# Kernel optimization log

Measured on AMD Instinct MI355X. Metric: run time of the kernel, lower is better.

Reference implementation:

```python
import math
import jax, jax.numpy as jnp
from jax import lax
import numpy as np

D_MODEL = 2048
BATCH = 2
SEQ = 8192
DEPTH = 1
DEC_BATCH = 32
DEC_SEQ = 16
PAST_LEN = 1024

CHUNK = 64
Q_BLOCK = 128
HEAD_DIM = 128
N_DIFF_HEADS = D_MODEL // (2 * HEAD_DIM)
N_FOX_HEADS = D_MODEL // (2 * HEAD_DIM)
DIFF_QK_DIM = HEAD_DIM // 2
DIFF_W = N_DIFF_HEADS * HEAD_DIM
FOX_W = N_FOX_HEADS * HEAD_DIM
D_FF = 4 * D_MODEL
CONV_WIDTH = 3
REL_BUCKETS = 32
REL_MAX_DIST = 128
N_IN = 3 * DIFF_W + 3 * FOX_W + N_FOX_HEADS + 2 * D_MODEL
EPS = 1e-6
NEG_INF = -1e30


def _rms(x, g):
    xf = x.astype(jnp.float32)
    y = xf * lax.rsqrt(jnp.mean(xf * xf, axis=-1, keepdims=True) + EPS)
    return (y * g.astype(jnp.float32)).astype(x.dtype)


def _t5_bucket(rel):
    nb = REL_BUCKETS // 2
    max_exact = nb // 2
    n = jnp.abs(rel)
    nf = jnp.maximum(n, 1).astype(jnp.float32)
    large = max_exact + (jnp.log(nf / max_exact) / math.log(REL_MAX_DIST / max_exact)
                         * (nb - max_exact)).astype(jnp.int32)
    large = jnp.minimum(large, nb - 1)
    return jnp.where(rel > 0, nb, 0) + jnp.where(n < max_exact, n, large)


def _lambda(lq1, lk1, lq2, lk2, lam_init):
    f = lambda a: a.astype(jnp.float32)
    return jnp.exp(jnp.sum(f(lq1) * f(lk1))) - jnp.exp(jnp.sum(f(lq2) * f(lk2))) + lam_init


def _project(xn, w_in, b_forget):
    B, T, _ = xn.shape
    z = xn @ w_in
    cuts = np.cumsum([DIFF_W, DIFF_W, DIFF_W, FOX_W, FOX_W, FOX_W, N_FOX_HEADS]).tolist()
    qd, kd, vd, qf, kf, vf, fl, gl = jnp.split(z, cuts, axis=-1)
    heads = lambda a: a.reshape(B, T, -1, HEAD_DIM)
    logf = jax.nn.log_sigmoid((fl + b_forget).astype(jnp.float32))
    gates = jax.nn.sigmoid(gl)
    return heads(qd), heads(kd), heads(vd), heads(qf), heads(kf), heads(vf), logf, gates


def _attend(qd, qf, fq, qpos, kd, vd, kf, vf, fk, kpos, rel_table, lam):
    f32 = jnp.float32
    rel = kpos[None, :] - qpos[:, None]
    bias = jnp.transpose(rel_table.astype(f32)[_t5_bucket(rel)], (2, 0, 1))[None]
    chunk_ok = (kpos[None, :] // CHUNK) <= (qpos[:, None] // CHUNK)
    sd = DIFF_QK_DIM ** -0.5
    s1 = jnp.einsum('bqhd,bkhd->bhqk', qd[..., :DIFF_QK_DIM], kd[..., :DIFF_QK_DIM],
                    preferred_element_type=f32) * sd + bias
    s2 = jnp.einsum('bqhd,bkhd->bhqk', qd[..., DIFF_QK_DIM:], kd[..., DIFF_QK_DIM:],
                    preferred_element_type=f32) * sd + bias
    a1 = jax.nn.softmax(jnp.where(chunk_ok, s1, NEG_INF), axis=-1)
    a2 = jax.nn.softmax(jnp.where(chunk_ok, s2, NEG_INF), axis=-1)
    od = jnp.einsum('bhqk,bkhd->bqhd', (a1 - lam * a2).astype(vd.dtype), vd)
    tok_ok = kpos[None, :] <= qpos[:, None]
    decay = jnp.swapaxes(fq, 1, 2)[..., :, None] - jnp.swapaxes(fk, 1, 2)[..., None, :]
    sf = jnp.einsum('bqhd,bkhd->bhqk', qf, kf, preferred_element_type=f32) * HEAD_DIM ** -0.5 + decay
    af = jax.nn.softmax(jnp.where(tok_ok, sf, NEG_INF), axis=-1)
    of = jnp.einsum('bhqk,bkhd->bqhd', af.astype(vf.dtype), vf)
    return od, of


def _prompt_attention(qd, kd, vd, qf, kf, vf, logf, rel_table, lam):
    B, S = qd.shape[:2]
    F = jnp.cumsum(logf, axis=1)
    pos = jnp.arange(S)

    def blk(i):
        qs = i * Q_BLOCK
        sl = lambda a: lax.dynamic_slice_in_dim(a, qs, Q_BLOCK, axis=1)
        return _attend(sl(qd), sl(qf), sl(F), qs + jnp.arange(Q_BLOCK),
                       kd, vd, kf, vf, F, pos, rel_table, lam)

    od, of = lax.map(blk, jnp.arange(S // Q_BLOCK))
    unblock = lambda a: jnp.swapaxes(a, 0, 1).reshape(B, S, a.shape[3], a.shape[4])
    return unblock(od), unblock(of)


def _merge(od, of, gates, subln, lam_init, w_bd, w_bf, w_out):
    B, T = od.shape[:2]
    od = _rms(od, subln) * (1.0 - lam_init)
    yd = od.reshape(B, T, DIFF_W) @ w_bd
    yf = of.reshape(B, T, FOX_W) @ w_bf
    ga, gb = jnp.split(gates, 2, axis=-1)
    return (ga * yd + gb * yf) @ w_out


def _conv_ffn(xn, conv_prev, w_up, conv_w, conv_b, w_down):
    T = xn.shape[1]
    a, b = jnp.split(xn @ w_up, 2, axis=-1)
    a_ext = jnp.concatenate([conv_prev.astype(a.dtype), a], axis=1)
    ac = sum(conv_w[k] * a_ext[:, k:k + T] for k in range(CONV_WIDTH)) + conv_b
    return (jax.nn.gelu(ac, approximate=True) * b) @ w_down, a_ext[:, T:]


def _layer(h, past, rel_table, lam, lam_init, pre1, w_in, b_forget, subln, w_bd, w_bf,
           w_out, post1, pre2, w_up, conv_w, conv_b, w_down, post2):
    B, T, _ = h.shape
    qd, kd, vd, qf, kf, vf, logf, gates = _project(_rms(h, pre1), w_in, b_forget)
    if past is None:
        od, of = _prompt_attention(qd, kd, vd, qf, kf, vf, logf, rel_table, lam)
        conv_prev = jnp.zeros((B, CONV_WIDTH - 1, D_FF), h.dtype)
    else:
        pk, pv, pfk, pfv, plogf, conv_prev = past
        P = pk.shape[1]
        cat = lambda c, n: jnp.concatenate([c.astype(n.dtype), n], axis=1)
        F = jnp.cumsum(jnp.concatenate([plogf.astype(jnp.float32), logf], axis=1), axis=1)
        od, of = _attend(qd, qf, F[:, P:], P + jnp.arange(T), cat(pk, kd), cat(pv, vd),
                         cat(pfk, kf), cat(pfv, vf), F, jnp.arange(P + T), rel_table, lam)
    h = h + _rms(_merge(od, of, gates, subln, lam_init, w_bd, w_bf, w_out), post1)
    ff, conv_state = _conv_ffn(_rms(h, pre2), conv_prev, w_up, conv_w, conv_b, w_down)
    h = h + _rms(ff, post2)
    return h, (kd, vd, kf, vf, logf, conv_state)


def setup_inputs(seed: int = 0) -> dict:
    key = jax.random.key(seed)
    ks = jax.random.split(key, 32)
    nrm = lambda k, shape, s=1.0: s * jax.random.normal(k, shape, jnp.float32)
    gain = lambda k, shape: 1.0 + 0.05 * jax.random.normal(k, shape, jnp.float32)
    return {
        "x_prompt": nrm(ks[0], (BATCH, SEQ, D_MODEL)),
        "x_sample": nrm(ks[1], (DEC_BATCH, DEC_SEQ, D_MODEL)),
        "cache_diff_k": nrm(ks[2], (DEPTH, DEC_BATCH, PAST_LEN, N_DIFF_HEADS, HEAD_DIM)),
        "cache_diff_v": nrm(ks[3], (DEPTH, DEC_BATCH, PAST_LEN, N_DIFF_HEADS, HEAD_DIM)),
        "cache_fox_k": nrm(ks[4], (DEPTH, DEC_BATCH, PAST_LEN, N_FOX_HEADS, HEAD_DIM)),
        "cache_fox_v": nrm(ks[5], (DEPTH, DEC_BATCH, PAST_LEN, N_FOX_HEADS, HEAD_DIM)),
        "cache_fox_logf": jax.nn.log_sigmoid(nrm(ks[6], (DEPTH, DEC_BATCH, PAST_LEN, N_FOX_HEADS))),
        "state_ffn_conv": nrm(ks[7], (DEPTH, DEC_BATCH, CONV_WIDTH - 1, D_FF)),
        "rel_table": nrm(ks[8], (REL_BUCKETS, N_DIFF_HEADS), 0.5),
        "pre_norm1": gain(ks[9], (DEPTH, D_MODEL)),
        "w_in": nrm(ks[10], (DEPTH, D_MODEL, N_IN), D_MODEL ** -0.5),
        "b_forget": nrm(ks[11], (DEPTH, N_FOX_HEADS), 0.1),
        "lam_q1": nrm(ks[12], (DEPTH, DIFF_QK_DIM), 0.1),
        "lam_k1": nrm(ks[13], (DEPTH, DIFF_QK_DIM), 0.1),
        "lam_q2": nrm(ks[14], (DEPTH, DIFF_QK_DIM), 0.1),
        "lam_k2": nrm(ks[15], (DEPTH, DIFF_QK_DIM), 0.1),
        "diff_subln": gain(ks[16], (DEPTH, HEAD_DIM)),
        "w_branch_diff": nrm(ks[17], (DEPTH, DIFF_W, D_MODEL), DIFF_W ** -0.5),
        "w_branch_fox": nrm(ks[18], (DEPTH, FOX_W, D_MODEL), FOX_W ** -0.5),
        "w_out": nrm(ks[19], (DEPTH, D_MODEL, D_MODEL), D_MODEL ** -0.5),
        "post_norm1": gain(ks[20], (DEPTH, D_MODEL)),
        "pre_norm2": gain(ks[21], (DEPTH, D_MODEL)),
        "w_up": nrm(ks[22], (DEPTH, D_MODEL, 2 * D_FF), D_MODEL ** -0.5),
        "conv_w": nrm(ks[23], (DEPTH, CONV_WIDTH, D_FF), CONV_WIDTH ** -0.5),
        "conv_b": nrm(ks[24], (DEPTH, D_FF), 0.01),
        "w_down": nrm(ks[25], (DEPTH, D_FF, D_MODEL), D_FF ** -0.5),
        "post_norm2": gain(ks[26], (DEPTH, D_MODEL)),
    }


def reference(x_prompt, x_sample, cache_diff_k, cache_diff_v, cache_fox_k, cache_fox_v,
              cache_fox_logf, state_ffn_conv, rel_table, pre_norm1, w_in, b_forget,
              lam_q1, lam_k1, lam_q2, lam_k2, diff_subln, w_branch_diff, w_branch_fox,
              w_out, post_norm1, pre_norm2, w_up, conv_w, conv_b, w_down, post_norm2):
    hp, hs = x_prompt, x_sample
    new_p, new_s = [], []
    for l in range(DEPTH):
        lam_init = 0.8 - 0.6 * math.exp(-0.3 * l)
        lam = _lambda(lam_q1[l], lam_k1[l], lam_q2[l], lam_k2[l], lam_init)
        params = (pre_norm1[l], w_in[l], b_forget[l], diff_subln[l], w_branch_diff[l],
                  w_branch_fox[l], w_out[l], post_norm1[l], pre_norm2[l], w_up[l],
                  conv_w[l], conv_b[l], w_down[l], post_norm2[l])
        hp, sp = _layer(hp, None, rel_table, lam, lam_init, *params)
        past = (cache_diff_k[l], cache_diff_v[l], cache_fox_k[l], cache_fox_v[l],
                cache_fox_logf[l], state_ffn_conv[l])
        hs, ss = _layer(hs, past, rel_table, lam, lam_init, *params)
        new_p.append(sp)
        new_s.append(ss)
    st = lambda lst, i: jnp.stack([e[i] for e in lst])
    return (hp, hs,
            st(new_p, 0), st(new_p, 1), st(new_p, 2), st(new_p, 3), st(new_p, 4), st(new_p, 5),
            st(new_s, 0), st(new_s, 1), st(new_s, 2), st(new_s, 3), st(new_s, 4), st(new_s, 5))
```

## Files before the change

kernel.hip:

```cpp
#include <hip/hip_runtime.h>
#include <hip/hip_bf16.h>
#include <hip/hip_cooperative_groups.h>
#include <cstdio>
#include <cstdint>
namespace cg = cooperative_groups;

constexpr int DM = 2048, SEQ = 8192, MP = 16384, MSAMP = 512, MT = 16896, PAST = 1024, DFF = 8192;
constexpr int NIN = 10248, NIN_PAD = 10496;
constexpr float EPS = 1e-6f, LOG2E = 1.4426950408889634f;
constexpr float SC_D = 0.125f * LOG2E, SC_F = 0.08838834764831845f * LOG2E;
constexpr float LAM_INIT = 0.2f;
constexpr size_t O_Y = 0, O_DKP = 34603008, O_DVP = 51380224, O_FKP = 68157440, O_FVP = 84934656, O_LFP = 101711872, O_CVP = 101842944,
                 O_DKS = 101875712, O_DVS = 102400000, O_FKS = 102924288, O_FVS = 103448576, O_LFS = 103972864, O_CVS = 103976960, O_END = 104501248;
constexpr size_t MiB = 1u << 20;
constexpr size_t WS_WT_IN = 0, WS_WT_MRG = 41 * MiB, WS_WT_OUT = 49 * MiB, WS_WT_UP = 57 * MiB, WS_WT_DN = 121 * MiB, WS_XN = 153 * MiB,
                 WS_QKV = 219 * MiB, WS_GATES = 417 * MiB, WS_LOGF = 549 * MiB, WS_ATT = 550 * MiB, WS_T1 = 616 * MiB, WS_G = 682 * MiB,
                 WS_MO = 748 * MiB, WS_HH = 219 * MiB, WS_TAIL = 814 * MiB, WS_HEAD = 819 * MiB, WS_END = 828 * MiB;
constexpr int LDS_BYTES = 155648;
constexpr int MISC_OFF = 155520;
constexpr size_t WS_BAR = 549 * MiB + 800 * 1024, BAR_BYTES = 16384;
constexpr int STG_OFF = 135168;
constexpr int XBUF_OFF = 131072;

#define LAS __attribute__((address_space(3)))
// ... 413 lines not shown
  constexpr int NQ = MODE == 0 ? 4 : 8;
  const int tid = threadIdx.x, wid = tid >> 6, lane = tid & 63, r32 = lane & 31, hi = lane >> 5;
  const long rowbase = (long)b * SEQ;
  const int qg = wid >> 1, map = wid & 1;
  const int qw = MODE == 0 ? 128 * u + 32 * qg : 256 * u + 32 * wid;
  const int NT = MODE == 0 ? 2 * u + 2 : 4 * u + 4;
  const int NTw = MODE == 0 ? 2 * u + 1 + (qg >> 1) : 4 * u + (wid >> 1) + 1;
  const int kcolB = MODE == 0 ? map * 128 : 0;
  const bf16_t* Qb = P.qkv + (size_t)(MODE == 0 ? 0 : 3) * MT * 1024;
  const bf16_t* Kh = P.qkv + (size_t)(MODE == 0 ? 1 : 4) * MT * 1024 + rowbase * 1024 + h * 128;
  const bf16_t* Vh = P.qkv + (size_t)(MODE == 0 ? 2 : 5) * MT * 1024 + rowbase * 1024 + h * 128;
  char* V_lds = lds + OFF_V; char* K_lds = lds + OFF_K;
  float* wsf = (float*)(lds + OFF_WS) + wid * 64; float* li_l = wsf; float* al_l = wsf + 32;
  const float* lut = (const float*)(lds + OFF_LUT); const float* Gl = (const float*)(lds + OFF_G);
  bf16x8 qr[NQ];
  { const bf16_t* Qw = Qb + (rowbase + qw + r32) * 1024 + h * 128 + (MODE == 0 ? map * 64 : 0) + hi * 8;
#pragma unroll
    for (int d0 = 0; d0 < NQ; ++d0) qr[d0] = *(const bf16x8*)(Qw + d0 * 16); }
  const int sr = tid >> 4, sc = (tid & 15) * 8, vst0 = v_st(sr, sc), vst1 = v_st(32 + sr, sc);
  const int vb0 = (int)(uintptr_t)V_lds + v_rd_base(lane);
  bf16x8 vs0, vs1, ks0, ks1;
#define SLOAD(k0) do { vs0 = *(const bf16x8*)(Vh + (long)((k0) + sr) * 1024 + sc); vs1 = *(const bf16x8*)(Vh + (long)((k0) + 32 + sr) * 1024 + sc); \
    ks0 = *(const bf16x8*)(Kh + (long)((k0) + sr) * 1024 + sc); ks1 = *(const bf16x8*)(Kh + (long)((k0) + 32 + sr) * 1024 + sc); } while (0)
#define SWRITE(bb) do { *(bf16x8*)(V_lds + (bb) * SHM_V + vst0) = vs0; *(bf16x8*)(V_lds + (bb) * SHM_V + vst1) = vs1; const int kc = sc * 2; \
    *(bf16x8*)(K_lds + (bb) * SHM_K + KSWZ(sr, kc)) = ks0; *(bf16x8*)(K_lds + (bb) * SHM_K + KSWZ(32 + sr, kc)) = ks1; } while (0)
  float mref = 0.f, l_reg = 0.f; f32x16 o[4], negm;
#pragma unroll
  for (int d = 0; d < 4; ++d) o[d] = f32x16{};
  float b15 = 0.f; if (MODE == 0) b15 = P.rel_table[15 * 8 + h] * LOG2E;
#pragma unroll
  for (int r = 0; r < 16; ++r) negm[r] = b15;
  SLOAD(j0 * 64); SWRITE(j0 & 1); if (j0 + 1 < NT) SLOAD((j0 + 1) * 64);
  __syncthreads();
  for (int j = j0; j < NT; ++j) {
    const int buf = j & 1;
    if (j < NTw) {
      f32x16 p0, p1;
      const bool far = (MODE == 0) && (j * 64 + 63 <= qw - 128);
      if (far) { p0 = negm; p1 = negm; }
      else if (MODE == 0) { const int idx0 = j * 64 - (qw + r32) + 255;
#pragma unroll
        for (int r = 0; r < 16; ++r) { p0[r] = lut[idx0 + crow(r, hi)] - mref; p1[r] = lut[idx0 + 32 + crow(r, hi)] - mref; }
      } else {
#pragma unroll
        for (int r = 0; r < 16; ++r) { p0[r] = Gl[j * 64 + crow(r, hi)] - mref; p1[r] = Gl[j * 64 + 32 + crow(r, hi)] - mref; }
      }
      const char* Ks = K_lds + buf * SHM_K;
#pragma unroll
      for (int d0 = 0; d0 < NQ; ++d0) { const int cb = kcolB + (d0 * 16 + hi * 8) * 2;
        const bf16x8 k0 = *(const bf16x8*)(Ks + KSWZ(r32, cb)); const bf16x8 k1 = *(const bf16x8*)(Ks + KSWZ(32 + r32, cb));
        p0 = __builtin_amdgcn_mfma_f32_32x32x16_bf16(k0, qr[d0], p0, 0, 0, 0);
        p1 = __builtin_amdgcn_mfma_f32_32x32x16_bf16(k1, qr[d0], p1, 0, 0, 0); }
      if (MODE == 1) {
        if (j * 64 + 63 > qw) { const int qq = qw + r32;
#pragma unroll
          for (int r = 0; r < 16; ++r) { const int key = j * 64 + crow(r, hi); if (key > qq) p0[r] = -1e30f; if (key + 32 > qq) p1[r] = -1e30f; }
        }
      }
#define PK4(Pv, BASE, OUT) do { unsigned a0 = cvt_pk_bf16(Pv[BASE + 0], Pv[BASE + 1]), a1 = cvt_pk_bf16(Pv[BASE + 2], Pv[BASE + 3]);   \
    unsigned b0 = cvt_pk_bf16(Pv[BASE + 4], Pv[BASE + 5]), b1 = cvt_pk_bf16(Pv[BASE + 6], Pv[BASE + 7]);                              \
    auto r0 = __builtin_amdgcn_permlane32_swap(a0, b0, false, false); auto r1 = __builtin_amdgcn_permlane32_swap(a1, b1, false, false); \
    u32x4 w = {r0[0], r1[0], r0[1], r1[1]}; OUT = *reinterpret_cast<bf16x8*>(&w); } while (0)
#define SM_HALF(PV, PO, ADJ, PAa, PAb) do { \
      float pm_ = PV[0]; \
      _Pragma("unroll") for (int r = 1; r < 16; ++r) pm_ = fmaxf(pm_, PV[r]); \
      { auto rr = __builtin_amdgcn_permlane32_swap(__float_as_uint(pm_), __float_as_uint(pm_), false, false); pm_ = fmaxf(__uint_as_float(rr[0]), __uint_as_float(rr[1])); } \
      if (__any(pm_ > THR)) { const float dl = fmaxf(pm_, 0.f); mref += dl; \
        _Pragma("unroll") for (int r = 0; r < 16; ++r) { PV[r] -= dl; if (ADJ) PO[r] -= dl; if (MODE == 0) negm[r] -= dl; } \
        const float f = __builtin_amdgcn_exp2f(-dl); l_reg *= f; \
        if (hi == 0) al_l[r32] = f; asm volatile("s_waitcnt lgkmcnt(0)" ::: "memory"); \
        _Pragma("unroll") for (int r = 0; r < 16; ++r) { const float fr_ = al_l[crow(r, hi)]; \
          _Pragma("unroll") for (int d = 0; d < 4; ++d) o[d][r] *= fr_; } } \
      _Pragma("unroll") for (int r = 0; r < 16; ++r) PV[r] = __builtin_amdgcn_exp2f(PV[r]); \
      { float ps = PV[0]; \
        _Pragma("unroll") for (int r = 1; r < 16; ++r) ps += PV[r]; \
        auto rr = __builtin_amdgcn_permlane32_swap(__float_as_uint(ps), __float_as_uint(ps), false, false); l_reg += __uint_as_float(rr[0]) + __uint_as_float(rr[1]); } \
      PK4(PV, 0, PAa); PK4(PV, 8, PAb); } while (0)
      const int vb = vb0 + buf * SHM_V;
      bf16x8 pa0, pa1, pa2, pa3;
      SM_HALF(p0, p1, 1, pa0, pa1);
      pv_ks<0>(o, vb, pa0); pv_ks<1>(o, vb, pa1);
      SM_HALF(p1, p0, 0, pa2, pa3);
      pv_ks<2>(o, vb, pa2); pv_ks<3>(o, vb, pa3);
#undef SM_HALF
#undef PK4
    }
    if (j + 1 < NT) { SWRITE(buf ^ 1); if (j + 2 < NT) SLOAD((j + 2) * 64); }
    __syncthreads();
  }
#undef SLOAD
#undef SWRITE
  if (hi == 0) li_l[r32] = l_reg; asm volatile("s_waitcnt lgkmcnt(0)" ::: "memory");
  float rli[16];
#pragma unroll
  for (int r = 0; r < 16; ++r) rli[r] = __builtin_amdgcn_rcpf(li_l[crow(r, hi)]);
  if (MODE == 1) {
    bf16_t* Ow = P.att + (size_t)(rowbase + qw) * 2048 + 1024 + h * 128 + r32;
#pragma unroll
    for (int r = 0; r < 16; ++r) { const int orow = crow(r, hi);
#pragma unroll
      for (int d0 = 0; d0 < 4; ++d0) Ow[(size_t)orow * 2048 + d0 * 32] = (bf16_t)(cvt_pk_bf16(o[d0][r] * rli[r], 0.f) & 0xffffu); }
  } else {
    float* xo = (float*)(lds + (map ? OFF_XCH : OFF_G)) + qg * (32 * 128);
#pragma unroll
    for (int r = 0; r < 16; ++r) { const int orow = crow(r, hi);
#pragma unroll
      for (int d0 = 0; d0 < 4; ++d0) xo[orow * 128 + d0 * 32 + r32] = o[d0][r] * rli[r]; }
    __syncthreads();
    { const int row = tid >> 2, q4 = tid & 3;
      const float* x1 = (const float*)(lds + OFF_G) + row * 128 + 32 * q4; const float* x2 = (const float*)(lds + OFF_XCH) + row * 128 + 32 * q4;
      f32x4 v[8]; float ss = 0.f;
#pragma unroll
      for (int i = 0; i < 8; ++i) { v[i] = *(const f32x4*)(x1 + 4 * i) - lam * *(const f32x4*)(x2 + 4 * i); ss += (v[i].x * v[i].x + v[i].y * v[i].y) + (v[i].z * v[i].z + v[i].w * v[i].w); }
      ss += __shfl_xor(ss, 1); ss += __shfl_xor(ss, 2);
      const float rs = rsqrtf(ss * (1.f / 128.f) + EPS) * (1.f - LAM_INIT);
      bf16_t* Ow = P.att + (size_t)(rowbase + 128 * u + row) * 2048 + h * 128 + 32 * q4;
#pragma unroll
      for (int i = 0; i < 4; ++i) { const f32x4 s0 = *(const f32x4*)(P.subln + 32 * q4 + 8 * i), s1 = *(const f32x4*)(P.subln + 32 * q4 + 8 * i + 4);
        *(u32x4*)(Ow + 8 * i) = pack8(v[2 * i] * s0 * rs, v[2 * i + 1] * s1 * rs); } }
    __syncthreads();
  }
}

__device__ __forceinline__ int fox_setup(const float* logf, const float* nrm, int b, int h, int q0, char* lds) {
  const int tid = threadIdx.x, wid = tid >> 6, lane = tid & 63;
  float* Gl = (float*)(lds + OFF_G); float* wt = (float*)(lds + OFF_WS);
  const float* src = logf + ((size_t)b * SEQ + (size_t)tid * 16) * 8 + h;
  float loc[16]; float s = 0.f;
#pragma unroll
  for (int i = 0; i < 16; ++i) { s += src[i * 8]; loc[i] = s; }
  float inc = s;
#pragma unroll
  for (int o = 1; o < 64; o <<= 1) { const float t = __shfl_up(inc, o); if (lane >= o) inc += t; }
  __syncthreads();
  if (lane == 63) wt[wid] = inc;
  __syncthreads();
  float off = inc - s;
  for (int w = 0; w < wid; ++w) off += wt[w];
#pragma unroll
  for (int i = 0; i < 16; ++i) Gl[tid * 16 + i] = (off + loc[i]) * LOG2E;
  __syncthreads();
  const float fref = Gl[q0];
  __syncthreads();
#pragma unroll
  for (int i = 0; i < 16; ++i) Gl[tid * 16 + i] = fref - Gl[tid * 16 + i];
  __syncthreads();
  const float* nq = nrm + (b * 8 + h) * 4; const float* nk = nrm + 64 + (b * 8 + h) * 4;
  const float smax = sqrtf((nq[0] + nq[1]) + (nq[2] + nq[3])) * sqrtf((nk[0] + nk[1]) + (nk[2] + nk[3])) * 1.02f;
  const float thr = -(2.f * smax + 64.f);
  int lo = 0, hi = q0 >> 6;
  while (lo < hi) { const int mid = (lo + hi) >> 1; if (Gl[mid * 64 + 63] > thr) hi = mid; else lo = mid + 1; }
  return __builtin_amdgcn_readfirstlane(lo);
}
__device__ __forceinline__ void diff_setup(const float* rel_table, int h, char* lds) {
  float* lut = (float*)(lds + OFF_LUT);
  __syncthreads();
  for (int i = threadIdx.x; i < 320; i += 512) lut[i] = rel_table[t5_bucket(i - 255) * 8 + h] * LOG2E;
  __syncthreads();
}
#undef SBAR
}

namespace smp {
constexpr int SST = 1056;
constexpr int OFF_S1 = 0, OFF_S2 = 67584, OFF_F = 135168, OFF_RED = 67584;
struct SampP { const bf16_t* qkv; const float* logf; const float* ck[2]; const float* cv[2]; const float* clogf; bf16_t* att; const float* rel_table; const float* subln; };

__device__ __forceinline__ bf16x8 ld8f(const float* p) { const f32x4 a = *(const f32x4*)p, b = *(const f32x4*)(p + 4); const u32x4 w = pack8(a, b); return __builtin_bit_cast(bf16x8, w); }

template <int BR>
__device__ __forceinline__ void sample_unit(const SampP& P, int bs, int h, char* lds, float lam) {
  const int tid = threadIdx.x, wid = tid >> 6, lane = tid & 63, l15 = lane & 15, g = lane >> 4;
  float* S1 = (float*)(lds + OFF_S1); float* S2 = (float*)(lds + OFF_S2); float* Fl = (float*)(lds + OFF_F); float* red = (float*)(lds + OFF_RED);
  const size_t qrow = (size_t)MP + bs * 16;
  const bf16_t* Qb = P.qkv + (size_t)(BR == 0 ? 0 : 3) * MT * 1024 + (qrow + l15) * 1024 + h * 128 + 8 * g;
  const bf16_t* Kn = P.qkv + (size_t)(BR == 0 ? 1 : 4) * MT * 1024 + qrow * 1024 + h * 128;
  const bf16_t* Vn = P.qkv + (size_t)(BR == 0 ? 2 : 5) * MT * 1024 + qrow * 1024 + h * 128;
  const float* Kc = P.ck[BR] + ((size_t)bs * PAST * 8 + h) * 128;
  const float* Vc = P.cv[BR] + ((size_t)bs * PAST * 8 + h) * 128;
  bf16x8 qf[4];
#pragma unroll
  for (int s = 0; s < 4; ++s) qf[s] = *(const bf16x8*)(Qb + 32 * s);
  __syncthreads();
  if (BR == 1) {
    if (wid == 0) {
      float loc[17]; float s = 0.f;
#pragma unroll
      for (int i = 0; i < 17; ++i) { const int j = lane * 17 + i; float v = 0.f;
        if (j < PAST) v = P.clogf[((size_t)bs * PAST + j) * 8 + h]; else if (j < PAST + 16) v = P.logf[(qrow + (j - PAST)) * 8 + h];
        s += v; loc[i] = s; }
      float inc = s;
#pragma unroll
      for (int o = 1; o < 64; o <<= 1) { const float t = __shfl_up(inc, o); if (lane >= o) inc += t; }
      const float off = inc - s;
#pragma unroll
      for (int i = 0; i < 17; ++i) { const int j = lane * 17 + i; if (j < PAST + 16) Fl[j] = (off + loc[i]) * LOG2E; }
    }
    __syncthreads();
  }
#define LOADK(KF, kb_) do { if ((kb_) < 64) { const float* kp = Kc + (size_t)(16 * (kb_) + l15) * 1024 + 8 * g; \
      _Pragma("unroll") for (int s = 0; s < 4; ++s) KF[s] = ld8f(kp + 32 * s); } \
    else { const bf16_t* kp = Kn + (size_t)l15 * 1024 + 8 * g; _Pragma("unroll") for (int s = 0; s < 4; ++s) KF[s] = *(const bf16x8*)(kp + 32 * s); } } while (0)
#define SCOREK(KF, kb_) do { const int key0 = 16 * (kb_) + 4 * g; \
    if (BR == 1) { f32x4 a = {0.f, 0.f, 0.f, 0.f}; \
      _Pragma("unroll") for (int s = 0; s < 4; ++s) a = __builtin_amdgcn_mfma_f32_16x16x32_bf16(KF[s], qf[s], a, 0, 0, 0); \
      const float fq = Fl[PAST + l15]; \
      _Pragma("unroll") for (int i = 0; i < 4; ++i) { const int key = key0 + i; a[i] = key > PAST + l15 ? -1e30f : a[i] + (fq - Fl[key]); } \
      *(f32x4*)(S1 + l15 * SST + key0) = a; \
    } else { f32x4 a1 = {0.f, 0.f, 0.f, 0.f}, a2 = {0.f, 0.f, 0.f, 0.f}; \
      a1 = __builtin_amdgcn_mfma_f32_16x16x32_bf16(KF[0], qf[0], a1, 0, 0, 0); a1 = __builtin_amdgcn_mfma_f32_16x16x32_bf16(KF[1], qf[1], a1, 0, 0, 0); \
      a2 = __builtin_amdgcn_mfma_f32_16x16x32_bf16(KF[2], qf[2], a2, 0, 0, 0); a2 = __builtin_amdgcn_mfma_f32_16x16x32_bf16(KF[3], qf[3], a2, 0, 0, 0); \
      _Pragma("unroll") for (int i = 0; i < 4; ++i) { const float bias = P.rel_table[t5_bucket(key0 + i - (PAST + l15)) * 8 + h] * LOG2E; a1[i] += bias; a2[i] += bias; } \
      *(f32x4*)(S1 + l15 * SST + key0) = a1; *(f32x4*)(S2 + l15 * SST + key0) = a2; } } while (0)
  for (int kb = wid; kb < 65; kb += 16) {
    bf16x8 kfa[4], kfb[4]; const bool two = kb + 8 < 65;
    LOADK(kfa, kb); if (two) LOADK(kfb, kb + 8);
    SCOREK(kfa, kb); if (two) SCOREK(kfb, kb + 8);
  }
#undef LOADK
#undef SCOREK
  __syncthreads();
#pragma unroll
  for (int rr = 0; rr < 2; ++rr) { const int q = 2 * wid + rr;
#pragma unroll
    for (int mp = 0; mp < (BR == 0 ? 2 : 1); ++mp) { float* S = (mp == 0 ? S1 : S2) + q * SST;
      float mx = -1e30f; for (int j = lane; j < PAST + 16; j += 64) mx = fmaxf(mx, S[j]);
      mx = wave_max(mx);
      float sm = 0.f; for (int j = lane; j < PAST + 16; j += 64) { const float e = __builtin_amdgcn_exp2f(S[j] - mx); S[j] = e; sm += e; }
      sm = wave_sum(sm); const float inv = 1.f / sm;
      for (int j = lane; j < PAST + 16; j += 64) S[j] *= inv; }
    if (BR == 0) { float* A = S1 + q * SST; const float* Bm = S2 + q * SST; for (int j = lane; j < PAST + 16; j += 64) A[j] -= lam * Bm[j]; }
  }
  __syncthreads();
  { const int hf = lane >> 5, l31 = lane & 31;
    f32x4 acc[16];
#pragma unroll
    for (int q = 0; q < 16; ++q) acc[q] = (f32x4){0.f, 0.f, 0.f, 0.f};
#pragma unroll 1
    for (int k5 = 0; k5 < 5; ++k5) { const int keyb = 130 * wid + 26 * k5 + hf;
      f32x4 v[13];
#pragma unroll
      for (int e = 0; e < 13; ++e) { const int key = keyb + 2 * e;
        if (key < PAST) v[e] = *(const f32x4*)(Vc + (size_t)key * 1024 + 4 * l31);
        else { const u32x2 w = *(const u32x2*)(Vn + (size_t)(key - PAST) * 1024 + 4 * l31); v[e] = (f32x4){bflo(w.x), bfhi(w.x), bflo(w.y), bfhi(w.y)}; } }
#pragma unroll
      for (int e = 0; e < 13; ++e) { const float* sp = S1 + keyb + 2 * e;
#pragma unroll
        for (int q = 0; q < 16; ++q) acc[q] += sp[q * SST] * v[e];
        asm volatile("" ::: "memory"); }
    }
#pragma unroll
    for (int q = 0; q < 16; ++q) {
#pragma unroll
      for (int i = 0; i < 4; ++i) acc[q][i] += __shfl_xor(acc[q][i], 32); }
    __syncthreads();
    if (hf == 0) {
#pragma unroll
      for (int q = 0; q < 16; ++q) *(f32x4*)(red + (wid * 16 + q) * 128 + 4 * l31) = acc[q]; }
  }
  __syncthreads();
  { const int q = tid >> 5, d4 = (tid & 31) * 4; f32x4 o = {0.f, 0.f, 0.f, 0.f};
#pragma unroll
    for (int w = 0; w < 8; ++w) o += *(const f32x4*)(red + (w * 16 + q) * 128 + d4);
    if (BR == 0) { float ss = o[0] * o[0] + o[1] * o[1] + o[2] * o[2] + o[3] * o[3];
#pragma unroll
      for (int s = 1; s < 32; s <<= 1) ss += __shfl_xor(ss, s);
      const float rs = rsqrtf(ss * (1.f / 128.f) + EPS) * (1.f - LAM_INIT); const f32x4 sl = *(const f32x4*)(P.subln + d4); o = o * sl * rs; }
    u32x2 w; w.x = cvt_pk_bf16(o[0], o[1]); w.y = cvt_pk_bf16(o[2], o[3]);
    *(u32x2*)(P.att + (qrow + q) * 2048 + (BR == 0 ? 0 : 1024) + h * 128 + d4) = w; }
}
}

__device__ __forceinline__ int src_col(int mode, int n) {
  if (mode == 0) return n;
  if (mode == 1) return n < 6144 ? n : (n < 10240 ? n + 8 : (n < 10248 ? n - 10240 + 6144 : -1));
  const int pn = n >> 8, j = n & 255; return j < 128 ? pn * 128 + j : DFF + pn * 128 + (j - 128);
}
__device__ __forceinline__ void transpose_item(const float* W, int Nsrc, int mode, bf16_t* WT, int ldwt, int koff, int nblk, LAS float* scr, int item, int lane) {
  const int kb = item / nblk, nb = item % nblk, k0 = 64 * kb, n0 = 32 * nb;
  const int sc = src_col(mode, n0 + (lane & 31));
  float tv[32]; const float* wp = W + (size_t)(k0 + (lane >> 5)) * Nsrc + (sc >= 0 ? sc : 0);
#pragma unroll
  for (int i = 0; i < 32; ++i) tv[i] = __builtin_nontemporal_load(wp + (size_t)(2 * i) * Nsrc);
#pragma unroll
  for (int i = 0; i < 32; ++i) scr[(2 * i + (lane >> 5)) * 33 + (lane & 31)] = sc >= 0 ? tv[i] : 0.f;
  asm volatile("s_waitcnt lgkmcnt(0)" ::: "memory");
  const int c = lane & 7;
#pragma unroll
  for (int j = 0; j < 4; ++j) { const int n = (lane >> 3) + 8 * j; const LAS float* s = scr + (8 * c) * 33 + n;
    u32x4 o; o.x = cvt_pk_bf16(s[0 * 33], s[1 * 33]); o.y = cvt_pk_bf16(s[2 * 33], s[3 * 33]); o.z = cvt_pk_bf16(s[4 * 33], s[5 * 33]); o.w = cvt_pk_bf16(s[6 * 33], s[7 * 33]);
    *(u32x4*)(WT + (size_t)(n0 + n) * ldwt + koff + k0 + 8 * c) = o; }
  asm volatile("s_waitcnt lgkmcnt(0)" ::: "memory");
}

#define XB_TMO      128
#define XB_XCNT(j)  (256  + 64 * (j))
#define XB_XSUB(j)  (1280 + 64 * (j))
#define XB_XGEN(j)  (2304 + 64 * (j))
#define XB_TOP      3328
#define XB_TOPGEN   3392
#define XCD_BAR_WORDS 3456
#define XB_SPIN_CAP (1u << 18)

__device__ __forceinline__ unsigned xb_ld(unsigned* p)              { return __hip_atomic_load(p, __ATOMIC_RELAXED, __HIP_MEMORY_SCOPE_AGENT); }
__device__ __forceinline__ unsigned xb_add(unsigned* p, unsigned v) { return __hip_atomic_fetch_add(p, v, __ATOMIC_RELAXED, __HIP_MEMORY_SCOPE_AGENT); }
__device__ __forceinline__ unsigned xb_xcc_id() { return (unsigned)__builtin_amdgcn_s_getreg((3 << 11) | 20) & 0xFu; }
#define XB_SPIN(cond, bar) do { unsigned _sp = 0; while (cond) { __builtin_amdgcn_s_sleep(1); \
    if ((++_sp & 255u) == 0u) { if (xb_ld(&(bar)[XB_TMO])) break; if (_sp > XB_SPIN_CAP) { atomicAdd(&(bar)[XB_TMO], 1u); break; } } } } while (0)

struct XcdBarrier {
    unsigned* bar; unsigned x;
    volatile LAS unsigned* st;
};

__device__ __forceinline__ XcdBarrier xcd_barrier_post(unsigned* bar, volatile LAS unsigned* st) {
    XcdBarrier b; b.bar = bar; b.x = xb_xcc_id(); b.st = st;
    if (threadIdx.x == 0) (void)xb_add(&bar[XB_XCNT(b.x)], 1u);
    return b;
}
__device__ __forceinline__ void xcd_barrier_complete(unsigned* bar, unsigned x, unsigned& nloc, unsigned& nx) {
    const unsigned G = gridDim.x * gridDim.y * gridDim.z;
    unsigned sum, cnt, mine, sp = 0u;
    for (;;) {
        sum = 0u; cnt = 0u; mine = 0u;
#pragma unroll
        for (unsigned j = 0; j < 16; ++j) { const unsigned c = xb_ld(&bar[XB_XCNT(j)]); sum += c; cnt += (c > 0u) ? 1u : 0u; mine = (j == x) ? c : mine; }
        if (sum == G) break;
        __builtin_amdgcn_s_sleep(1);
        if ((++sp & 255u) == 0u) { if (xb_ld(&bar[XB_TMO])) break; if (sp > XB_SPIN_CAP) { atomicAdd(&bar[XB_TMO], 1u); break; } }
    }
    nloc = mine > 0u ? mine : 1u; nx = cnt > 0u ? cnt : 1u;
}

__device__ __forceinline__ void xcd_barrier(const XcdBarrier& b) {
    asm volatile("s_waitcnt vmcnt(0)" ::: "memory");
    __syncthreads();
    if (threadIdx.x == 0) {
        unsigned* bar = b.bar;
        __builtin_amdgcn_s_waitcnt(0);
        unsigned nloc = b.st[0], nx = b.st[1];
        if (nloc == 0u) { xcd_barrier_complete(bar, b.x, nloc, nx); b.st[0] = nloc; b.st[1] = nx; }
        const unsigned old = xb_add(&bar[XB_XSUB(b.x)], 1u);
        const unsigned gen = old / nloc;
        if (old + 1u == (gen + 1u) * nloc) {
            __builtin_amdgcn_fence(__ATOMIC_RELEASE, "agent");
            asm volatile("s_waitcnt vmcnt(0)" ::: "memory");
            const unsigned og = xb_add(&bar[XB_TOP], 1u);
            const unsigned tg = og / nx;
            if (og + 1u == (tg + 1u) * nx) xb_add(&bar[XB_TOPGEN], 1u);
            else XB_SPIN(xb_ld(&bar[XB_TOPGEN]) == tg, bar);
            __builtin_amdgcn_fence(__ATOMIC_ACQUIRE, "agent");
            xb_add(&bar[XB_XGEN(b.x)], 1u);
            asm volatile("s_waitcnt vmcnt(0)" ::: "memory");
        } else {
            XB_SPIN(xb_ld(&bar[XB_XGEN(b.x)]) == gen, bar);
            __builtin_amdgcn_fence(__ATOMIC_ACQUIRE, "agent");
            asm volatile("s_waitcnt vmcnt(0)" ::: "memory");
        }
    }
    __syncthreads();
}

__device__ __forceinline__ void transpose_item64(const float* W, int Nsrc, int mode, bf16_t* WT, int ldwt, int koff, int nblk, LAS float* scr, int item, int lane) {
  const int kb = item / nblk, nb = item % nblk, k0 = 64 * kb, n0 = 64 * nb;
  const int kr = lane >> 4, nq = (lane & 15) * 4;
  const int sc = src_col(mode, n0 + nq);
  const float* wp = W + (size_t)(k0 + kr) * Nsrc + (sc >= 0 ? sc : 0);
  f32x4 tv[16];
#pragma unroll
  for (int i = 0; i < 16; ++i) tv[i] = __builtin_nontemporal_load((const f32x4*)(wp + (size_t)(4 * i) * Nsrc));
#pragma unroll
  for (int i = 0; i < 16; ++i) { LAS float* d = scr + (4 * i + kr) * 65 + nq; const f32x4 v = sc >= 0 ? tv[i] : (f32x4){0.f, 0.f, 0.f, 0.f}; d[0] = v.x; d[1] = v.y; d[2] = v.z; d[3] = v.w; }
  asm volatile("s_waitcnt lgkmcnt(0)" ::: "memory");
  const int c = lane & 7, nl = lane >> 3;
#pragma unroll
  for (int j = 0; j < 8; ++j) { const int n = nl + 8 * j; const LAS float* s = scr + (8 * c) * 65 + n;
    u32x4 o; o.x = cvt_pk_bf16(s[0 * 65], s[1 * 65]); o.y = cvt_pk_bf16(s[2 * 65], s[3 * 65]); o.z = cvt_pk_bf16(s[4 * 65], s[5 * 65]); o.w = cvt_pk_bf16(s[6 * 65], s[7 * 65]);
    *(u32x4*)(WT + (size_t)(n0 + n) * ldwt + koff + k0 + 8 * c) = o; }
  asm volatile("s_waitcnt lgkmcnt(0)" ::: "memory");
}

struct Args { const float* in[27]; float* out; unsigned char* ws; int ph_lo, ph_hi; };

__global__ void __launch_bounds__(512, 2) mega_fwd(Args a) {
  extern __shared__ __attribute__((aligned(16))) unsigned char lds[];
  cg::grid_group grid = cg::this_grid();
  const int tid = threadIdx.x, lane = tid & 63, wave = __builtin_amdgcn_readfirstlane(tid >> 6);
  const int G = gridDim.x, bx = blockIdx.x;
  const int gw = bx * 8 + wave, NGW = G * 8;
  unsigned char* ws = a.ws; float* out = a.out;
  const float* x_p = a.in[0]; const float* x_s = a.in[1];
  bf16_t* WT_IN = (bf16_t*)(ws + WS_WT_IN); bf16_t* WT_MRG = (bf16_t*)(ws + WS_WT_MRG); bf16_t* WT_OUT = (bf16_t*)(ws + WS_WT_OUT);
  bf16_t* WT_UP = (bf16_t*)(ws + WS_WT_UP); bf16_t* WT_DN = (bf16_t*)(ws + WS_WT_DN); bf16_t* XN = (bf16_t*)(ws + WS_XN);
  bf16_t* QKV = (bf16_t*)(ws + WS_QKV); bf16_t* GATES = (bf16_t*)(ws + WS_GATES); float* LOGF = (float*)(ws + WS_LOGF);
  bf16_t* ATT = (bf16_t*)(ws + WS_ATT); bf16_t* T1 = (bf16_t*)(ws + WS_T1); bf16_t* GB = (bf16_t*)(ws + WS_G); bf16_t* MO = (bf16_t*)(ws + WS_MO);
  bf16_t* HH = (bf16_t*)(ws + WS_HH); float* TAIL = (float*)(ws + WS_TAIL); float* HEAD = (float*)(ws + WS_HEAD); float* PART = (float*)(ws + WS_ATT); float* NRM = (float*)(ws + WS_LOGF + 768 * 1024);
  PG8_LAS unsigned char* ldsl = (PG8_LAS unsigned char*)lds;
  const int lo = a.ph_lo, hi = a.ph_hi;
  volatile LAS unsigned* MISC = (volatile LAS unsigned*)((LAS unsigned char*)lds + MISC_OFF);
  if (tid < 32) MISC[tid] = 0u;
  __syncthreads();
  const XcdBarrier bar = xcd_barrier_post((unsigned*)(ws + WS_BAR), MISC + 8);
#ifndef PHMASK
#define PHMASK 0x3ff
#endif
#define IN(k) (((PHMASK >> (k)) & 1) && lo <= (k) && (k) < hi)
#ifndef DUPPH
#define DUPPH -1
#endif
#ifndef DUPATT
#define DUPATT 0
#endif
#define ATTREP(m) (((DUPATT) & (m)) ? 2 : 1)
#define REPS(k) ((DUPPH) == (k) ? 2 : 1)
#define SEAM(k) do { if (IN(k) && IN((k) + 1)) { if (lo < 0) grid.sync(); else xcd_barrier(bar); } } while (0)

  if (IN(0)) _Pragma("nounroll") for (int rep_ = 0; rep_ < REPS(0); ++rep_) {
    LAS float* scr = (LAS float*)(ldsl + wave * 16896);
    constexpr int I_IN = 32 * 164;
    for (int it = gw; it < I_IN; it += NGW) transpose_item64(a.in[10], NIN, 1, WT_IN, 2048, 0, 164, scr, it, lane);
    if (bx == 0 && tid < 128) NRM[tid] = 0.f;
    const float* gain = a.in[9];
    for (int m0 = gw; m0 < MT; m0 += 2 * NGW) {
      const int m1 = (m0 + NGW < MT) ? m0 + NGW : m0;
      const float* xr0 = m0 < MP ? x_p + (size_t)m0 * DM : x_s + (size_t)(m0 - MP) * DM;
      const float* xr1 = m1 < MP ? x_p + (size_t)m1 * DM : x_s + (size_t)(m1 - MP) * DM;
      f32x4 va[8], vb[8]; float sa = 0.f, sb = 0.f;
#pragma unroll
      for (int j = 0; j < 8; ++j) { va[j] = *(const f32x4*)(xr0 + 4 * (64 * j + lane)); vb[j] = *(const f32x4*)(xr1 + 4 * (64 * j + lane)); }
#pragma unroll
      for (int j = 0; j < 8; ++j) { sa += (va[j].x * va[j].x + va[j].y * va[j].y) + (va[j].z * va[j].z + va[j].w * va[j].w); sb += (vb[j].x * vb[j].x + vb[j].y * vb[j].y) + (vb[j].z * vb[j].z + vb[j].w * vb[j].w); }
      const float ra = rsqrtf(wave_sum(sa) * (1.f / DM) + EPS), rb = rsqrtf(wave_sum(sb) * (1.f / DM) + EPS);
#pragma unroll
      for (int j = 0; j < 8; ++j) { const f32x4 gn = *(const f32x4*)(gain + 4 * (64 * j + lane)); const f32x4 ya = va[j] * ra * gn, yb = vb[j] * rb * gn;
        u32x2 w; w.x = cvt_pk_bf16(ya.x, ya.y); w.y = cvt_pk_bf16(ya.z, ya.w); *(u32x2*)(XN + (size_t)m0 * DM + 4 * (64 * j + lane)) = w;
        if (m1 != m0) { u32x2 w2; w2.x = cvt_pk_bf16(yb.x, yb.y); w2.y = cvt_pk_bf16(yb.z, yb.w); *(u32x2*)(XN + (size_t)m1 * DM + 4 * (64 * j + lane)) = w2; } }
    }
  }
  SEAM(0);
  if (IN(1)) _Pragma("nounroll") for (int rep_ = 0; rep_ < REPS(1); ++rep_) {
    pg8::Gemm g{XN, WT_IN, 2048, 2048, MT, NIN_PAD, 2048}; pg8::StaticOrder S; S.init(MT, NIN_PAD, G, bx, 2048);
    pg8::EpiIn E{QKV, GATES, LOGF, out, a.in[11], NRM, (PG8_LAS float*)(ldsl + STG_OFF)};
    pg8::gemm_phase<pg8::EpiIn, pg8::StaticOrder, true, true>(ldsl, g, S, E);
  }
  SEAM(1);
  if (IN(2)) {
    float lam;
    { const float d1 = wave_sum(a.in[12][lane] * a.in[13][lane]), d2 = wave_sum(a.in[14][lane] * a.in[15][lane]); lam = expf(d1) - expf(d2) + LAM_INIT; }
    const att::AttnP P{QKV, LOGF, ATT, a.in[8], a.in[16]};
    const int vcu = (G % 8 == 0) ? (bx & 7) * (G >> 3) + (bx >> 3) : bx;
#define CONVERT_REST() do { LAS float* scr = (LAS float*)(ldsl + wave * 16896); __syncthreads(); \
      constexpr int I_BD = 16 * 32, I_OUT = 32 * 32, I_UP = 32 * 256, I_DN = 128 * 32, NIT = 2 * I_BD + I_OUT + I_UP + I_DN; \
      for (int it = gw; it < NIT; it += NGW) { int r = it; \
        if (r < I_BD) { transpose_item64(a.in[17], 2048, 0, WT_MRG, 2048, 0, 32, scr, r, lane); continue; } r -= I_BD; \
        if (r < I_BD) { transpose_item64(a.in[18], 2048, 0, WT_MRG, 2048, 1024, 32, scr, r, lane); continue; } r -= I_BD; \
        if (r < I_OUT) { transpose_item64(a.in[19], 2048, 0, WT_OUT, 2048, 0, 32, scr, r, lane); continue; } r -= I_OUT; \
        if (r < I_UP) { transpose_item64(a.in[22], 16384, 2, WT_UP, 2048, 0, 256, scr, r, lane); continue; } r -= I_UP; \
        transpose_item64(a.in[25], 2048, 0, WT_DN, 8192, 0, 32, scr, r, lane); } \
      __syncthreads(); } while (0)
    if ((bx & 1) == 0) CONVERT_REST();
#ifndef ATTSUB
#define ATTSUB 7
#endif
    if (ATTSUB & 1) for (int pi_ = vcu; pi_ < 512 * ATTREP(1); pi_ += G) { const int pi = pi_ & 511; const int bh = pi >> 5, s = pi & 31, b = bh >> 3, h = bh & 7;
      att::diff_setup(a.in[8], h, (char*)lds);
      att::attn_unit<0>(P, b, h, s, 0, (char*)lds, lam);
      att::attn_unit<0>(P, b, h, 63 - s, 0, (char*)lds, lam); }
    if (ATTSUB & 2) for (int pi_ = vcu; pi_ < 256 * ATTREP(2); pi_ += G) { const int pi = pi_ & 255; const int bh = pi >> 4, s = pi & 15, b = bh >> 3, h = bh & 7;
      { const int j0 = att::fox_setup(LOGF, NRM, b, h, 256 * s, (char*)lds); att::attn_unit<1>(P, b, h, s, j0, (char*)lds, lam); }
      { const int j0 = att::fox_setup(LOGF, NRM, b, h, 256 * (31 - s), (char*)lds); att::attn_unit<1>(P, b, h, 31 - s, j0, (char*)lds, lam); } }
    const smp::SampP SP{QKV, LOGF, {a.in[2], a.in[4]}, {a.in[3], a.in[5]}, a.in[6], ATT, a.in[8], a.in[16]};
    if (ATTSUB & 4) for (int ui_ = bx; ui_ < 512 * ATTREP(4); ui_ += G) { const int ui = ui_ & 511; const int br = ui >> 8, bsh = ui & 255, bs = bsh >> 3, h = bsh & 7;
      if (br == 0) smp::sample_unit<0>(SP, bs, h, (char*)lds, lam); else smp::sample_unit<1>(SP, bs, h, (char*)lds, lam); }
    __syncthreads();
    if (bx & 1) CONVERT_REST();
#undef CONVERT_REST
  }
  SEAM(2);
  if (IN(3)) _Pragma("nounroll") for (int rep_ = 0; rep_ < REPS(3); ++rep_) {
    pg8::StaticOrder S; S.init(MT, 2048, G, bx, 1024);
    { pg8::Gemm g{ATT, WT_MRG, 2048, 2048, MT, 2048, 1024}; pg8::EpiMerge<0> E{GATES, T1, GB};
      pg8::gemm_phase<pg8::EpiMerge<0>, pg8::StaticOrder, true, true>(ldsl, g, S, E); }
    { pg8::Gemm g{ATT + 1024, WT_MRG + 1024, 2048, 2048, MT, 2048, 1024}; pg8::EpiMerge<1> E{GATES, T1, GB};
      pg8::gemm_phase<pg8::EpiMerge<1>, pg8::StaticOrder, true, true>(ldsl, g, S, E); }
  }
  SEAM(3);
  if (IN(4)) _Pragma("nounroll") for (int rep_ = 0; rep_ < REPS(4); ++rep_) {
    pg8::Gemm g{GB, WT_OUT, 2048, 2048, MT, 2048, 2048}; pg8::SplitOrder S; S.init(G, bx, 2048);
    pg8::EpiPlain E{MO, 2048, PART};
    pg8::gemm_phase<pg8::EpiPlain, pg8::SplitOrder, true, true>(ldsl, g, S, E);
  }
  SEAM(4);
  if (IN(5)) _Pragma("nounroll") for (int rep_ = 0; rep_ < REPS(5); ++rep_) {
    const float* g1 = a.in[20]; const float* g2 = a.in[21];
    for (int m = gw; m < MT; m += NGW) {
      const float* xrow = m < MP ? x_p + (size_t)m * DM : x_s + (size_t)(m - MP) * DM;
      f32x4 xin[8];
#pragma unroll
      for (int j = 0; j < 8; ++j) xin[j] = *(const f32x4*)(xrow + 4 * (64 * j + lane));
      f32x4 v[8]; float ss = 0.f;
#pragma unroll
      for (int j = 0; j < 8; ++j) {
        if (m < MP) { const u32x2 w = *(const u32x2*)(MO + (size_t)m * DM + 4 * (64 * j + lane)); v[j] = (f32x4){bflo(w.x), bfhi(w.x), bflo(w.y), bfhi(w.y)}; }
        else { v[j] = (f32x4){0.f, 0.f, 0.f, 0.f};
#pragma unroll
          for (int ks = 0; ks < 16; ++ks) v[j] += *(const f32x4*)(PART + ((size_t)ks * MSAMP + (m - MP)) * DM + 4 * (64 * j + lane)); }
        ss += (v[j].x * v[j].x + v[j].y * v[j].y) + (v[j].z * v[j].z + v[j].w * v[j].w); }
      const float r = rsqrtf(wave_sum(ss) * (1.f / DM) + EPS); float ss2 = 0.f;
#pragma unroll
      for (int j = 0; j < 8; ++j) { const f32x4 gn = *(const f32x4*)(g1 + 4 * (64 * j + lane)); const f32x4 xv = xin[j];
        v[j] = xv + v[j] * r * gn; *(f32x4*)(out + O_Y + (size_t)m * DM + 4 * (64 * j + lane)) = v[j];
        ss2 += (v[j].x * v[j].x + v[j].y * v[j].y) + (v[j].z * v[j].z + v[j].w * v[j].w); }
      const float r2 = rsqrtf(wave_sum(ss2) * (1.f / DM) + EPS);
#pragma unroll
      for (int j = 0; j < 8; ++j) { const f32x4 gn = *(const f32x4*)(g2 + 4 * (64 * j + lane)); const f32x4 y = v[j] * r2 * gn;
        u32x2 w; w.x = cvt_pk_bf16(y.x, y.y); w.y = cvt_pk_bf16(y.z, y.w); *(u32x2*)(XN + (size_t)m * DM + 4 * (64 * j + lane)) = w; }
    }
  }
  SEAM(5);
  if (IN(6)) _Pragma("nounroll") for (int rep_ = 0; rep_ < REPS(6); ++rep_) {
    pg8::Gemm g{XN, WT_UP, 2048, 2048, MT, 16384, 2048}; pg8::StaticOrder S; S.init(MT, 16384, G, bx, 2048);
    pg8::EpiUp E{HH, TAIL, HEAD, a.in[23], a.in[24], a.in[7], out, (PG8_LAS float*)(ldsl + XBUF_OFF)};
    pg8::gemm_phase<pg8::EpiUp, pg8::StaticOrder, true, true>(ldsl, g, S, E);
  }
  SEAM(6);
  if (IN(7)) {
    const float* cw = a.in[23]; const float* cb = a.in[24];
    for (int i = bx * 512 + tid; i < 64 * DFF; i += G * 512) { const int pm = i >> 13, c = i & (DFF - 1);
      const float* hp = HEAD + (size_t)pm * 4 * DFF + c; const float a0 = hp[0], b0 = hp[DFF], a1 = hp[2 * DFF], b1 = hp[3 * DFF];
      float t0 = 0.f, t1 = 0.f; if (pm & 31) { t0 = TAIL[((size_t)(pm - 1) * 2) * DFF + c]; t1 = TAIL[((size_t)(pm - 1) * 2 + 1) * DFF + c]; }
      const float w0 = cw[c], w1 = cw[DFF + c], w2 = cw[2 * DFF + c], bb = cb[c];
      const float ac0 = w0 * t0 + w1 * t1 + w2 * a0 + bb, ac1 = w0 * t1 + w1 * a0 + w2 * a1 + bb;
      HH[(size_t)(pm * 256) * DFF + c] = (bf16_t)(cvt_pk_bf16(gelu_tanh(ac0) * b0, 0.f) & 0xffffu);
      HH[(size_t)(pm * 256 + 1) * DFF + c] = (bf16_t)(cvt_pk_bf16(gelu_tanh(ac1) * b1, 0.f) & 0xffffu); }
  }
  SEAM(7);
  if (IN(8)) _Pragma("nounroll") for (int rep_ = 0; rep_ < REPS(8); ++rep_) {
    pg8::Gemm g{HH, WT_DN, 8192, 8192, MT, 2048, 8192}; pg8::SplitOrder S; S.init(G, bx, 8192);
    pg8::EpiPlain E{MO, 2048, PART};
    pg8::gemm_phase<pg8::EpiPlain, pg8::SplitOrder, true, true>(ldsl, g, S, E);
  }
  SEAM(8);
  if (IN(9)) {
    const float* g2 = a.in[26];
    for (int m = gw; m < MT; m += NGW) {
      f32x4 hin[8];
#pragma unroll
      for (int j = 0; j < 8; ++j) hin[j] = *(const f32x4*)(out + O_Y + (size_t)m * DM + 4 * (64 * j + lane));
      f32x4 v[8]; float ss = 0.f;
#pragma unroll
      for (int j = 0; j < 8; ++j) {
        if (m < MP) { const u32x2 w = *(const u32x2*)(MO + (size_t)m * DM + 4 * (64 * j + lane)); v[j] = (f32x4){bflo(w.x), bfhi(w.x), bflo(w.y), bfhi(w.y)}; }
        else { v[j] = (f32x4){0.f, 0.f, 0.f, 0.f};
#pragma unroll
          for (int ks = 0; ks < 16; ++ks) v[j] += *(const f32x4*)(PART + ((size_t)ks * MSAMP + (m - MP)) * DM + 4 * (64 * j + lane)); }
        ss += (v[j].x * v[j].x + v[j].y * v[j].y) + (v[j].z * v[j].z + v[j].w * v[j].w); }
      const float r = rsqrtf(wave_sum(ss) * (1.f / DM) + EPS);
#pragma unroll
      for (int j = 0; j < 8; ++j) { const f32x4 gn = *(const f32x4*)(g2 + 4 * (64 * j + lane)); float* yp = out + O_Y + (size_t)m * DM + 4 * (64 * j + lane);
        *(f32x4*)yp = hin[j] + v[j] * r * gn; }
    }
  }
#undef IN
#undef SEAM
}

extern "C" void kernel_launch(void* const* d_in, const int* in_sizes, int n_in, void* d_out, int out_size, void* d_ws, size_t ws_size, hipStream_t stream) {
  static int grid = 0;
  if (grid == 0) {
    if (n_in != 27 || in_sizes[0] != MP * DM || (size_t)out_size != O_END || ws_size < WS_END) {
      fprintf(stderr, "kernel_launch: unexpected shapes: n_in %d in0 %d out %d ws %zu (need %zu)\n", n_in, n_in > 0 ? in_sizes[0] : -1, out_size, ws_size, (size_t)WS_END); grid = -1; return; }
    int dev = 0, cus = 0, per_cu = 0;
    hipGetDevice(&dev); hipDeviceGetAttribute(&cus, hipDeviceAttributeMultiprocessorCount, dev);
    if (hipFuncSetAttribute((const void*)mega_fwd, hipFuncAttributeMaxDynamicSharedMemorySize, LDS_BYTES) != hipSuccess) { fprintf(stderr, "kernel_launch: hipFuncSetAttribute failed\n"); grid = -1; return; }
    if (hipOccupancyMaxActiveBlocksPerMultiprocessor(&per_cu, (const void*)mega_fwd, 512, LDS_BYTES) != hipSuccess || per_cu < 1) { fprintf(stderr, "kernel_launch: occupancy query gave %d\n", per_cu); per_cu = 1; }
    (void)hipGetLastError();
    grid = cus * 1;
    fprintf(stderr, "kernel_launch: cus %d per_cu %d grid %d ws %zu\n", cus, per_cu, grid, ws_size);
  }
  if (grid < 0) return;
  if (hipMemsetAsync((char*)d_ws + WS_BAR, 0, BAR_BYTES, stream) != hipSuccess) { fprintf(stderr, "kernel_launch: memset of the barrier words failed\n"); return; }
  Args a{};
  for (int i = 0; i < 27; ++i) a.in[i] = (const float*)d_in[i];
  a.out = (float*)d_out; a.ws = (unsigned char*)d_ws; a.ph_lo = 0; a.ph_hi = 10;
  void* args[] = {&a};
  hipError_t e = hipLaunchCooperativeKernel((const void*)mega_fwd, dim3(grid), dim3(512), args, LDS_BYTES, stream);
  if (e != hipSuccess) fprintf(stderr, "kernel_launch: cooperative launch failed: %s (grid %d)\n", hipGetErrorString(e), grid);
}
```

Measured before the change: 3.540 ms.

## Reuse fox cumsum for paired unit, shrink sample PV batches, simplify norm loop

The second forgetting-attention unit of each pair now rebases the already-computed log-forget prefix table in LDS by subtracting the new reference, instead of recomputing the cumulative sum from global memory. This removes a global read and block-wide scan per pair. The sample PV accumulation loop is split into 13 batches of 5 value loads instead of 5 batches of 13, lowering register pressure at the cost of less load-level parallelism. The RMSNorm prologue now handles one row per iteration instead of two. Correctness depends on the prefix table still being intact in LDS after the first unit, since the rebased values are relative to the previous reference.

After: 3.517 ms. No clear change (-0.7%).

```diff
diff --git a/kernel.hip b/kernel.hip
--- a/kernel.hip
+++ b/kernel.hip
@@ -589,6 +589,21 @@
   while (lo < hi) { const int mid = (lo + hi) >> 1; if (Gl[mid * 64 + 63] > thr) hi = mid; else lo = mid + 1; }
   return __builtin_amdgcn_readfirstlane(lo);
 }
+__device__ __forceinline__ int fox_rebase(const float* nrm, int b, int h, int q0, char* lds) {
+  const int tid = threadIdx.x; float* Gl = (float*)(lds + OFF_G);
+  __syncthreads();
+  const float c = Gl[q0];
+  __syncthreads();
+#pragma unroll
+  for (int i = 0; i < 16; ++i) Gl[tid * 16 + i] -= c;
+  __syncthreads();
+  const float* nq = nrm + (b * 8 + h) * 4; const float* nk = nrm + 64 + (b * 8 + h) * 4;
+  const float smax = sqrtf((nq[0] + nq[1]) + (nq[2] + nq[3])) * sqrtf((nk[0] + nk[1]) + (nk[2] + nk[3])) * 1.02f;
+  const float thr = -(2.f * smax + 64.f);
+  int lo = 0, hi = q0 >> 6;
+  while (lo < hi) { const int mid = (lo + hi) >> 1; if (Gl[mid * 64 + 63] > thr) hi = mid; else lo = mid + 1; }
+  return __builtin_amdgcn_readfirstlane(lo);
+}
 __device__ __forceinline__ void diff_setup(const float* rel_table, int h, char* lds) {
   float* lut = (float*)(lds + OFF_LUT);
   __syncthreads();
@@ -674,14 +689,14 @@
 #pragma unroll
     for (int q = 0; q < 16; ++q) acc[q] = (f32x4){0.f, 0.f, 0.f, 0.f};
 #pragma unroll 1
-    for (int k5 = 0; k5 < 5; ++k5) { const int keyb = 130 * wid + 26 * k5 + hf;
-      f32x4 v[13];
-#pragma unroll
-      for (int e = 0; e < 13; ++e) { const int key = keyb + 2 * e;
+    for (int k5 = 0; k5 < 13; ++k5) { const int keyb = 130 * wid + 10 * k5 + hf;
+      f32x4 v[5];
+#pragma unroll
+      for (int e = 0; e < 5; ++e) { const int key = keyb + 2 * e;
         if (key < PAST) v[e] = *(const f32x4*)(Vc + (size_t)key * 1024 + 4 * l31);
         else { const u32x2 w = *(const u32x2*)(Vn + (size_t)(key - PAST) * 1024 + 4 * l31); v[e] = (f32x4){bflo(w.x), bfhi(w.x), bflo(w.y), bfhi(w.y)}; } }
 #pragma unroll
-      for (int e = 0; e < 13; ++e) { const float* sp = S1 + keyb + 2 * e;
+      for (int e = 0; e < 5; ++e) { const float* sp = S1 + keyb + 2 * e;
 #pragma unroll
         for (int q = 0; q < 16; ++q) acc[q] += sp[q * SST] * v[e];
         asm volatile("" ::: "memory"); }
@@ -858,20 +873,15 @@
     for (int it = gw; it < I_IN; it += NGW) transpose_item64(a.in[10], NIN, 1, WT_IN, 2048, 0, 164, scr, it, lane);
     if (bx == 0 && tid < 128) NRM[tid] = 0.f;
     const float* gain = a.in[9];
-    for (int m0 = gw; m0 < MT; m0 += 2 * NGW) {
-      const int m1 = (m0 + NGW < MT) ? m0 + NGW : m0;
-      const float* xr0 = m0 < MP ? x_p + (size_t)m0 * DM : x_s + (size_t)(m0 - MP) * DM;
-      const float* xr1 = m1 < MP ? x_p + (size_t)m1 * DM : x_s + (size_t)(m1 - MP) * DM;
-      f32x4 va[8], vb[8]; float sa = 0.f, sb = 0.f;
-#pragma unroll
-      for (int j = 0; j < 8; ++j) { va[j] = *(const f32x4*)(xr0 + 4 * (64 * j + lane)); vb[j] = *(const f32x4*)(xr1 + 4 * (64 * j + lane)); }
-#pragma unroll
-      for (int j = 0; j < 8; ++j) { sa += (va[j].x * va[j].x + va[j].y * va[j].y) + (va[j].z * va[j].z + va[j].w * va[j].w); sb += (vb[j].x * vb[j].x + vb[j].y * vb[j].y) + (vb[j].z * vb[j].z + vb[j].w * vb[j].w); }
-      const float ra = rsqrtf(wave_sum(sa) * (1.f / DM) + EPS), rb = rsqrtf(wave_sum(sb) * (1.f / DM) + EPS);
-#pragma unroll
-      for (int j = 0; j < 8; ++j) { const f32x4 gn = *(const f32x4*)(gain + 4 * (64 * j + lane)); const f32x4 ya = va[j] * ra * gn, yb = vb[j] * rb * gn;
-        u32x2 w; w.x = cvt_pk_bf16(ya.x, ya.y); w.y = cvt_pk_bf16(ya.z, ya.w); *(u32x2*)(XN + (size_t)m0 * DM + 4 * (64 * j + lane)) = w;
-        if (m1 != m0) { u32x2 w2; w2.x = cvt_pk_bf16(yb.x, yb.y); w2.y = cvt_pk_bf16(yb.z, yb.w); *(u32x2*)(XN + (size_t)m1 * DM + 4 * (64 * j + lane)) = w2; } }
+    for (int m = gw; m < MT; m += NGW) {
+      const float* xrow = m < MP ? x_p + (size_t)m * DM : x_s + (size_t)(m - MP) * DM;
+      f32x4 v[8]; float ss = 0.f;
+#pragma unroll
+      for (int j = 0; j < 8; ++j) { v[j] = *(const f32x4*)(xrow + 4 * (64 * j + lane)); ss += (v[j].x * v[j].x + v[j].y * v[j].y) + (v[j].z * v[j].z + v[j].w * v[j].w); }
+      const float r = rsqrtf(wave_sum(ss) * (1.f / DM) + EPS);
+#pragma unroll
+      for (int j = 0; j < 8; ++j) { const f32x4 gn = *(const f32x4*)(gain + 4 * (64 * j + lane)); const f32x4 y = v[j] * r * gn;
+        u32x2 w; w.x = cvt_pk_bf16(y.x, y.y); w.y = cvt_pk_bf16(y.z, y.w); *(u32x2*)(XN + (size_t)m * DM + 4 * (64 * j + lane)) = w; }
     }
   }
   SEAM(0);
@@ -905,7 +915,7 @@
       att::attn_unit<0>(P, b, h, 63 - s, 0, (char*)lds, lam); }
     if (ATTSUB & 2) for (int pi_ = vcu; pi_ < 256 * ATTREP(2); pi_ += G) { const int pi = pi_ & 255; const int bh = pi >> 4, s = pi & 15, b = bh >> 3, h = bh & 7;
       { const int j0 = att::fox_setup(LOGF, NRM, b, h, 256 * s, (char*)lds); att::attn_unit<1>(P, b, h, s, j0, (char*)lds, lam); }
-      { const int j0 = att::fox_setup(LOGF, NRM, b, h, 256 * (31 - s), (char*)lds); att::attn_unit<1>(P, b, h, 31 - s, j0, (char*)lds, lam); } }
+      { const int j0 = att::fox_rebase(NRM, b, h, 256 * (31 - s), (char*)lds); att::attn_unit<1>(P, b, h, 31 - s, j0, (char*)lds, lam); } }
     const smp::SampP SP{QKV, LOGF, {a.in[2], a.in[4]}, {a.in[3], a.in[5]}, a.in[6], ATT, a.in[8], a.in[16]};
     if (ATTSUB & 4) for (int ui_ = bx; ui_ < 512 * ATTREP(4); ui_ += G) { const int ui = ui_ & 511; const int br = ui >> 8, bsh = ui & 255, bs = bsh >> 3, h = bsh & 7;
       if (br == 0) smp::sample_unit<0>(SP, bs, h, (char*)lds, lam); else smp::sample_unit<1>(SP, bs, h, (char*)lds, lam); }
```
